# Kernel tuning notes

Hardware: AMD Instinct MI355X
Metric: run time of the kernel (lower is better)

The kernel has to match this reference:

```python
"""Hybrid decoder trunk: parallel gated token mixers (multi-scale causal pooling + forgetting attention)
merged by per-channel sigmoid gates, sandwich RMSNorm, dense SwiGLU channel mixer, and 16 prepended
learned meta tokens.

Inputs:  x (BATCH, SEQ, D_MODEL) float32 plus learned parameters (stacked over DEPTH).
Output:  (BATCH, SEQ, D_MODEL) residual stream after DEPTH layers, meta tokens dropped.
"""
import math
import jax, jax.numpy as jnp
from jax import lax
import numpy as np

D_MODEL = 1024
BATCH = 4
SEQ = 8192
DEPTH = 4

META_TOKENS = 16
POOL_WIDTH = D_MODEL
POOL_WINDOWS = (2, 4, 8, 16)
POOL_GROUPS = len(POOL_WINDOWS)
POOL_GROUP_DIM = POOL_WIDTH // POOL_GROUPS
N_HEADS = 16
HEAD_DIM = 64
ATTN_WIDTH = N_HEADS * HEAD_DIM
Q_BLOCK = 128
ATTN_PAD = (-META_TOKENS) % Q_BLOCK
D_FF = int(math.ceil(8 * D_MODEL / 3 / 256) * 256)
RMS_EPS = 1e-6
NEG_INF = -1e30
SPLIT_SIZES = (POOL_WIDTH, ATTN_WIDTH, ATTN_WIDTH, ATTN_WIDTH, N_HEADS, D_MODEL, D_MODEL)
SPLIT_POINTS = tuple(int(v) for v in np.cumsum(SPLIT_SIZES)[:-1])
N_IN = int(sum(SPLIT_SIZES))


def rms_norm(x, g):
    xf = x.astype(jnp.float32)
    y = xf * lax.rsqrt(jnp.mean(xf * xf, axis=-1, keepdims=True) + RMS_EPS)
    return (y * g.astype(jnp.float32)).astype(x.dtype)


def multiscale_pool(u, w_pool, scale):
    """u: (B, T, POOL_WIDTH). Group g takes the causal trailing mean over POOL_WINDOWS[g] positions
    (cumulative-sum form, clipped at the sequence start) minus the token itself, then a per-group
    linear map; the concatenated groups are scaled per channel. Returns (B, T, D_MODEL)."""
    B, T, _ = u.shape
    ug = u.reshape(B, T, POOL_GROUPS, POOL_GROUP_DIM)
    c0 = jnp.concatenate(
        [jnp.zeros((B, 1, POOL_GROUPS, POOL_GROUP_DIM), jnp.float32),
         jnp.cumsum(ug.astype(jnp.float32), axis=1)], axis=1)
    pos1 = jnp.arange(1, T + 1)
    outs = []
    for g, w in enumerate(POOL_WINDOWS):
        lag_idx = jnp.maximum(pos1 - w, 0)
        window_sum = c0[:, 1:, g] - jnp.take(c0[:, :, g], lag_idx, axis=1)
        count = jnp.minimum(pos1, w).astype(jnp.float32)[None, :, None]
        diff = (window_sum / count).astype(u.dtype) - ug[:, :, g]
        outs.append(jnp.einsum('btc,cd->btd', diff, w_pool[g]))
    return jnp.concatenate(outs, axis=-1) * scale


def forgetting_attention(q, k, v, log_f):
    """q, k, v: (B, T, H, Dh); log_f: (B, T, H) log forget gates.
    logit[t, s] = q_t.k_s / sqrt(Dh) + sum_{s<j<=t} log f_j for s <= t. Queries swept in 128-blocks."""
    B, T, H, Dh = q.shape
    pad4 = ((0, 0), (ATTN_PAD, 0), (0, 0), (0, 0))
    q = jnp.pad(q, pad4)
    k = jnp.pad(k, pad4)
    v = jnp.pad(v, pad4)
    F = jnp.cumsum(jnp.pad(log_f.astype(jnp.float32), ((0, 0), (ATTN_PAD, 0), (0, 0))), axis=1)
    L = T + ATTN_PAD
    n_blocks = L // Q_BLOCK
    key_pos = jnp.arange(L)
    key_valid = key_pos >= ATTN_PAD
    F_k = jnp.transpose(F, (0, 2, 1))[:, :, None, :]
    scale = 1.0 / math.sqrt(Dh)

    def block(i):
        start = i * Q_BLOCK
        qb = lax.dynamic_slice_in_dim(q, start, Q_BLOCK, axis=1)
        Fq = lax.dynamic_slice_in_dim(F, start, Q_BLOCK, axis=1)
        s = jnp.einsum('bqhd,bkhd->bhqk', qb, k, preferred_element_type=jnp.float32) * scale
        s = s + jnp.transpose(Fq, (0, 2, 1))[:, :, :, None] - F_k
        q_pos = start + jnp.arange(Q_BLOCK)
        mask = (key_pos[None, :] <= q_pos[:, None]) & key_valid[None, :]
        s = jnp.where(mask[None, None], s, NEG_INF)
        p = jax.nn.softmax(s, axis=-1)
        return jnp.einsum('bhqk,bkhd->bqhd', p.astype(v.dtype), v)

    out = lax.map(block, jnp.arange(n_blocks))
    out = jnp.transpose(out, (1, 0, 2, 3, 4)).reshape(B, L, H, Dh)
    return out[:, ATTN_PAD:]


def setup_inputs(seed: int = 0) -> dict:
    key = jax.random.key(seed)
    ks = jax.random.split(key, 16)
    f32 = jnp.float32
    nrm = lambda k, shape, s: jax.random.normal(k, shape, f32) * s
    gain = lambda k: 1.0 + 0.05 * jax.random.normal(k, (DEPTH, D_MODEL), f32)
    return {
        "x": jax.random.normal(ks[0], (BATCH, SEQ, D_MODEL), f32),
        "meta_tokens": nrm(ks[1], (META_TOKENS, D_MODEL), 1.0),
        "norm_mix_pre": gain(ks[2]),
        "norm_mix_post": gain(ks[3]),
        "norm_ffn_pre": gain(ks[4]),
        "norm_ffn_post": gain(ks[5]),
        "w_in": nrm(ks[6], (DEPTH, D_MODEL, N_IN), D_MODEL ** -0.5),
        "b_forget": jax.random.uniform(ks[7], (DEPTH, N_HEADS), f32, 1.0, 4.0),
        "w_pool": nrm(ks[8], (DEPTH, POOL_GROUPS, POOL_GROUP_DIM, POOL_GROUP_DIM), POOL_GROUP_DIM ** -0.5),
        "pool_scale": 1.0 + 0.05 * jax.random.normal(ks[9], (DEPTH, D_MODEL), f32),
        "w_out": nrm(ks[10], (DEPTH, D_MODEL, D_MODEL), D_MODEL ** -0.5),
        "w_ffn_gate": nrm(ks[11], (DEPTH, D_MODEL, D_FF), D_MODEL ** -0.5),
        "w_ffn_up": nrm(ks[12], (DEPTH, D_MODEL, D_FF), D_MODEL ** -0.5),
        "w_ffn_down": nrm(ks[13], (DEPTH, D_FF, D_MODEL), D_FF ** -0.5),
    }


def reference(x, meta_tokens, norm_mix_pre, norm_mix_post, norm_ffn_pre, norm_ffn_post,
              w_in, b_forget, w_pool, pool_scale, w_out, w_ffn_gate, w_ffn_up, w_ffn_down):
    B = x.shape[0]
    meta = jnp.broadcast_to(meta_tokens[None].astype(x.dtype), (B, META_TOKENS, D_MODEL))
    h_res = jnp.concatenate([meta, x], axis=1)
    T = h_res.shape[1]
    for l in range(DEPTH):
        h = rms_norm(h_res, norm_mix_pre[l])
        proj = jnp.einsum('btd,dn->btn', h, w_in[l])
        u_pool, q, k, v, f_logit, g_pool, g_attn = jnp.split(proj, SPLIT_POINTS, axis=-1)
        y_pool = multiscale_pool(u_pool, w_pool[l], pool_scale[l])
        log_f = jax.nn.log_sigmoid(f_logit.astype(jnp.float32) + b_forget[l].astype(jnp.float32))
        y_attn = forgetting_attention(
            q.reshape(B, T, N_HEADS, HEAD_DIM), k.reshape(B, T, N_HEADS, HEAD_DIM),
            v.reshape(B, T, N_HEADS, HEAD_DIM), log_f).reshape(B, T, ATTN_WIDTH)
        merged = jax.nn.sigmoid(g_pool) * y_pool + jax.nn.sigmoid(g_attn) * y_attn
        mix_out = jnp.einsum('btd,de->bte', merged, w_out[l])
        h_res = h_res + rms_norm(mix_out, norm_mix_post[l])
        h = rms_norm(h_res, norm_ffn_pre[l])
        ff = jax.nn.silu(jnp.einsum('btd,df->btf', h, w_ffn_gate[l])) * jnp.einsum('btd,df->btf', h, w_ffn_up[l])
        ff_out = jnp.einsum('btf,fd->btd', ff, w_ffn_down[l])
        h_res = h_res + rms_norm(ff_out, norm_ffn_post[l])
    return h_res[:, META_TOKENS:]
```

## Files before the change

### kernel.hip

```cpp
#include <hip/hip_runtime.h>
#include <hip/hip_cooperative_groups.h>
#include <cstdio>
#include <cstdint>
namespace cg = cooperative_groups;

#define LAS __attribute__((address_space(3)))
__device__ __forceinline__ int tid_opaque() { int t = threadIdx.x; asm volatile("" : "+v"(t)); return t; }
typedef unsigned short bf16_t;
typedef short bf16x8 __attribute__((ext_vector_type(8)));
typedef short s16x4 __attribute__((ext_vector_type(4)));
typedef float f32x4 __attribute__((ext_vector_type(4)));
typedef float f32x2 __attribute__((ext_vector_type(2)));
typedef float f32x16 __attribute__((ext_vector_type(16)));
typedef unsigned u32x4 __attribute__((ext_vector_type(4)));
typedef unsigned u32x2 __attribute__((ext_vector_type(2)));
typedef __bf16 bf16x2_t __attribute__((ext_vector_type(2)));

constexpr int NB = 4, SEQ = 8192, META = 16, TT = SEQ + META, DM = 1024, NH = 16, HD = 64, DFF = 2816, DEPTH = 4;
constexpr int MREAL = NB * TT;
constexpr int MP = 33024;
constexpr int MM = NB * SEQ;
constexpr int NIN_SRC = 6160;
constexpr int NIN = 6400;
constexpr int NGU = 2 * DFF;
constexpr float RMS_EPS = 1e-6f;
constexpr float LOG2E = 1.4426950408889634f;
constexpr float C2 = 0.125f * LOG2E;
constexpr float NEGBIG = -1e30f;
__device__ __forceinline__ int compact_row(int b, int t) { return t < META ? MM + b * META + t : b * SEQ + (t - META); }

constexpr size_t MiB = 1u << 20;
constexpr size_t WS_CTL = 0;
constexpr size_t WS_LOGF = 1 * MiB;
constexpr size_t WS_FB = 4 * MiB;
constexpr size_t WS_RSTD = 7 * MiB;
constexpr size_t WS_WIN = 8 * MiB;
constexpr size_t WS_WOUT = 21 * MiB;
constexpr size_t WS_WGU = 23 * MiB;
constexpr size_t WS_WDN = 34 * MiB;
constexpr size_t SLOT = 65 * MiB;
constexpr size_t WS_HB = 40 * MiB;
constexpr size_t WS_Z = WS_HB + SLOT;
constexpr size_t WS_V = WS_Z + 3 * SLOT;
constexpr size_t WS_MIX = WS_V;
constexpr size_t WS_FF = WS_Z;
constexpr size_t WS_END = WS_Z + 6 * SLOT;
static_assert((size_t)MP * DM * 2 <= SLOT, "slot");
static_assert((size_t)MP * DFF * 2 <= 3 * SLOT, "ff overlay");
static_assert((size_t)NIN * DM * 2 <= 13 * MiB && (size_t)NGU * DM * 2 <= 11 * MiB && (size_t)DM * DFF * 2 <= 6 * MiB, "weights");

#ifndef PROBE_A_REPS
#define PROBE_A_REPS 1
#endif
#ifndef PROBE_C_REPS
#define PROBE_C_REPS 1
#endif
#ifndef PROBE_D_REPS
#define PROBE_D_REPS 1
#endif
#ifndef PROBE_E_REPS
#define PROBE_E_REPS 1
#endif
#ifndef PROBE_GEMM_REPS
#define PROBE_GEMM_REPS 1
#endif
#ifndef PROBE_ATT_REPS
#define PROBE_ATT_REPS 1
#endif
#ifndef PROBE_S_REPS
#define PROBE_S_REPS 1
#endif
#ifndef PROBE_CONV_REPS
#define PROBE_CONV_REPS 1
#endif
#ifndef PROBE_NORM_DRY
#define PROBE_NORM_DRY 0
#endif
#ifndef PROBE_SYNC_REPS
#define PROBE_SYNC_REPS 1
#endif
#define GSYNC() do { _Pragma("unroll 1") for (int rep_ = 0; rep_ < PROBE_SYNC_REPS; ++rep_) xcd_barrier((unsigned*)(params_opaque()->ws + WS_CTL) + CW_BAR, (volatile LAS unsigned*)(lds + LDS_XB)); } while (0)
constexpr int LDS_BYTES = 147456;
constexpr int LDS_BF = 139264;

namespace pg8 {
constexpr int BM = 256, BK = 64, HALF = 128, HTB = HALF * BK * 2, STAGE_BYTES = 8 * HTB, NXCD = 8, WGM = 4;
__host__ __device__ __forceinline__ int lds_byte(int r, int c) { const int st = (r >> 4) * 2 + (c >> 5), rr = r & 15, cc = c & 31, ob = rr * 64 + cc * 2; return st * 1024 + (ob ^ (((ob >> 9) & 1) << 5)); }
__host__ __device__ __forceinline__ void stage_rc(int b, int& R, int& C) { const int st = b / 1024, sb = b % 1024, swz = sb ^ (((sb >> 9) & 1) << 5); R = (st >> 1) * 16 + swz / 64; C = (st & 1) * 32 + (swz % 64) / 2; }
__host__ __device__ __forceinline__ int perm32(int rho) { const int n = rho >> 4, i = rho & 15; return 8 * (i >> 2) + 4 * n + (i & 3); }
struct Unit { int pm, pn; };
struct Gemm { const bf16_t* A; const bf16_t* Bt; int M, N, K; };
struct StaticOrder {
    int nM, nN, nwg, G, c;
    __device__ void init(int M, int N, int G_, int c_) { nM = M / BM; nN = N / BM; nwg = nM * nN; G = G_; c = c_; }
    __device__ bool next(int i, Unit& u) const {
        const long L = (long)i * G + c; if (L >= nwg) return false;
        int wgid = (int)L; { const int q = nwg / NXCD, r = nwg % NXCD, xcd = wgid % NXCD, off = wgid / NXCD; wgid = (xcd < r ? xcd * (q + 1) : r * (q + 1) + (xcd - r) * q) + off; }
        const int nig = WGM * nN, gid = wgid / nig, fm = gid * WGM, gsz = (nM - fm) < WGM ? (nM - fm) : WGM;
        u.pm = fm + ((wgid % nig) % gsz); u.pn = (wgid % nig) / gsz; return true;
    }
    __device__ __forceinline__ void a_ready(const Unit&) const {}
    __device__ __forceinline__ void done(const Unit&) const {}
};
__device__ __forceinline__ unsigned cvt_pk_bf16(float lo, float hi) { typedef float f2_ __attribute__((ext_vector_type(2))); typedef __bf16 b2_ __attribute__((ext_vector_type(2))); f2_ v = {lo, hi}; b2_ b = __builtin_convertvector(v, b2_); return __builtin_bit_cast(unsigned, b); }
__device__ __forceinline__ float sigmoidf_(float x) { return __builtin_amdgcn_rcpf(1.0f + __builtin_amdgcn_exp2f(-x * LOG2E)); }

struct EpiPlain {
    static constexpr bool PERM = true, AFTER_DRAIN = false;
    bf16_t* O; int ldc;
    __device__ __forceinline__ void operator()(const f32x4 (&acc)[2][2][4][2], const Unit& u, int wr, int wc, int fr, int fq) const {
        const int row0 = u.pm * BM + wr * 64 + fr; const int col0 = u.pn * BM + wc * 32 + 8 * fq;
#pragma unroll
        for (int ai = 0; ai < 2; ++ai)
#pragma unroll
            for (int m = 0; m < 4; ++m) { bf16_t* rowp = O + (size_t)(row0 + ai * HALF + m * 16) * ldc + col0;
#pragma unroll
                for (int bj = 0; bj < 2; ++bj) { const f32x4 v0 = acc[ai][bj][m][0], v1 = acc[ai][bj][m][1];
                    u32x4 w; w.x = cvt_pk_bf16(v0[0], v0[1]); w.y = cvt_pk_bf16(v0[2], v0[3]); w.z = cvt_pk_bf16(v1[0], v1[1]); w.w = cvt_pk_bf16(v1[2], v1[3]);
                    *(u32x4*)(rowp + bj * HALF) = w; } }
    }
};
struct EpiIn {
    static constexpr bool PERM = true, AFTER_DRAIN = false;
    bf16_t* Z; LAS const float* bfor; const float* rstd;
    __device__ __forceinline__ void operator()(const f32x4 (&acc)[2][2][4][2], const Unit& u, int wr, int wc, int fr, int fq) const {
        const int row0 = u.pm * BM + wr * 64 + fr + META * ((u.pm >> 5) + 1);
        if (u.pn < 24) {
            const int kind = u.pn >> 2; bf16_t* base = Z + (size_t)kind * (SLOT / 2); const int col0 = (u.pn & 3) * BM + wc * 32 + 8 * fq;
#pragma unroll
            for (int ai = 0; ai < 2; ++ai)
#pragma unroll
                for (int m = 0; m < 4; ++m) { bf16_t* rowp = base + (size_t)(row0 + ai * HALF + m * 16) * DM + col0;
                    const float rs = rstd[u.pm * BM + wr * 64 + fr + ai * HALF + m * 16];
#pragma unroll
                    for (int bj = 0; bj < 2; ++bj) { f32x4 v0 = acc[ai][bj][m][0] * rs, v1 = acc[ai][bj][m][1] * rs;
                        if (kind == 1) { v0 = v0 * C2; v1 = v1 * C2; }
                        else if (kind >= 4) {
#pragma unroll
                            for (int i = 0; i < 4; ++i) { v0[i] = sigmoidf_(v0[i]); v1[i] = sigmoidf_(v1[i]); } }
                        u32x4 w; w.x = cvt_pk_bf16(v0[0], v0[1]); w.y = cvt_pk_bf16(v0[2], v0[3]); w.z = cvt_pk_bf16(v1[0], v1[1]); w.w = cvt_pk_bf16(v1[2], v1[3]);
                        *(u32x4*)(rowp + bj * HALF) = w; } }
        } else if (wc == 0 && fq < 2) {
#pragma unroll
            for (int n = 0; n < 2; ++n)
#pragma unroll
                for (int i = 0; i < 4; ++i) { const int col = 8 * fq + 4 * n + i; const float bb = bfor[col];
#pragma unroll
                    for (int ai = 0; ai < 2; ++ai)
#pragma unroll
                        for (int m = 0; m < 4; ++m) { const int row = row0 + ai * HALF + m * 16; const float x = acc[ai][0][m][n][i] * rstd[u.pm * BM + wr * 64 + fr + ai * HALF + m * 16] + bb;
                            const float ls = fminf(x, 0.f) - __logf(1.0f + __expf(-fabsf(x)));
                            ((float*)((unsigned char*)Z - (WS_Z - WS_LOGF)))[(size_t)col * MP + row] = ls; } }
        }
    }
};
struct EpiSwiglu {
    static constexpr bool PERM = true, AFTER_DRAIN = false;
    bf16_t* O; const float* rstd;
    __device__ __forceinline__ void operator()(const f32x4 (&acc)[2][2][4][2], const Unit& u, int wr, int wc, int fr, int fq) const {
        const int row0 = u.pm * BM + wr * 64 + fr; const int col0 = u.pn * HALF + wc * 32 + 8 * fq;
#pragma unroll
        for (int ai = 0; ai < 2; ++ai)
#pragma unroll
            for (int m = 0; m < 4; ++m) { bf16_t* rowp = O + (size_t)(row0 + ai * HALF + m * 16) * DFF + col0;
                f32x4 r0, r1; const float rs = rstd[row0 + ai * HALF + m * 16];
#pragma unroll
                for (int i = 0; i < 4; ++i) { const float g0 = acc[ai][0][m][0][i] * rs, g1 = acc[ai][0][m][1][i] * rs;
                    r0[i] = g0 * sigmoidf_(g0) * (acc[ai][1][m][0][i] * rs); r1[i] = g1 * sigmoidf_(g1) * (acc[ai][1][m][1][i] * rs); }
                u32x4 w; w.x = cvt_pk_bf16(r0[0], r0[1]); w.y = cvt_pk_bf16(r0[2], r0[3]); w.z = cvt_pk_bf16(r1[0], r1[1]); w.w = cvt_pk_bf16(r1[2], r1[3]);
                *(u32x4*)rowp = w; }
    }
};

template <class Epi, class Sched, bool ALIGN_EPI = false>
__device__ __forceinline__ void gemm_phase(LAS unsigned char* lds, const Gemm g, const Sched& S, const Epi& E) {
    const int tid = tid_opaque(), wid = __builtin_amdgcn_readfirstlane(tid >> 6), lane = tid & 63, wr = wid >> 2, wc = wid & 3, fr = lane & 15, fq = lane >> 4;
    const int K = g.K, nt = K / BK;
    unsigned voffA[2], voffB[2];
#pragma unroll
    for (int i = 0; i < 2; ++i) { int R, C; stage_rc(tid * 16 + i * 8192, R, C); const int Rb = Epi::PERM ? ((R & ~31) + perm32(R & 31)) : R;
        voffA[i] = (unsigned)(R * K + C) * 2u; voffB[i] = (unsigned)(Rb * K + C) * 2u; }
    const size_t kstep = (size_t)(BK * 2);
    const size_t hstep = (size_t)HALF * K * 2;
    const size_t tstep = 2 * hstep;
    const unsigned ldsw = (unsigned)wid * 1024u;
    const int aoff = lds_byte(wr * 64 + fr, fq * 8), boff = lds_byte(wc * 32 + fr, fq * 8);
#define PG8_SA(b, h) (((b) * 2 + (h)) * HTB)
#define PG8_SB(b, h) ((4 + (b) * 2 + (h)) * HTB)
#define PG8_STAGE(bufoff, gbase, voff) do { _Pragma("unroll") for (int _i = 0; _i < 2; ++_i) \
        __builtin_amdgcn_global_load_lds((const unsigned*)((const char*)(gbase) + (voff)[_i]), (LAS unsigned*)(lds + (bufoff) + ldsw + _i * 8192), 16, 0, 0); } while (0)
#define PG8_LDA(dst, b, h) do { _Pragma("unroll") for (int m = 0; m < 4; ++m) _Pragma("unroll") for (int k = 0; k < 2; ++k) dst[m][k] = *(const LAS bf16x8*)(lds + PG8_SA(b, h) + aoff + m * 2048 + k * 1024); } while (0)
#define PG8_LDB(dst, b, h) do { _Pragma("unroll") for (int n = 0; n < 2; ++n) _Pragma("unroll") for (int k = 0; k < 2; ++k) dst[n][k] = *(const LAS bf16x8*)(lds + PG8_SB(b, h) + boff + n * 2048 + k * 1024); } while (0)
#define PG8_MMA(ai, bj, At, Bt) do { __builtin_amdgcn_s_setprio(1); _Pragma("unroll") for (int m = 0; m < 4; ++m) _Pragma("unroll") for (int n = 0; n < 2; ++n) _Pragma("unroll") for (int k = 0; k < 2; ++k) \
        acc[ai][bj][m][n] = __builtin_amdgcn_mfma_f32_16x16x32_bf16(Bt[n][k], At[m][k], acc[ai][bj][m][n], 0, 0, 0); __builtin_amdgcn_s_setprio(0); } while (0)
#define PG8_WAIT_V(n) asm volatile("s_waitcnt vmcnt(" #n ")" ::: "memory")
#define PG8_WAIT_L(n) asm volatile("s_waitcnt lgkmcnt(" #n ")" ::: "memory")
#define PG8_BAR __builtin_amdgcn_s_barrier()
#define PG8_SCHED __builtin_amdgcn_sched_barrier(0)
    Unit cur, nxt; int ui = 0;
    if (!S.next(0, cur)) return;
    f32x4 acc[2][2][4][2];
    float zf = 0.f; asm volatile("" : "+v"(zf));
#pragma unroll
    for (int a = 0; a < 2; ++a)
#pragma unroll
// ... 30 lines not shown
        }
        if constexpr (ALIGN_EPI) { if (wr == 0) PG8_BAR; }
        E(acc, cur, wr, wc, fr, fq); S.done(cur);
        if (!has_next) break;
#pragma unroll
        for (int a = 0; a < 2; ++a)
#pragma unroll
            for (int b = 0; b < 2; ++b)
#pragma unroll
                for (int m = 0; m < 4; ++m)
#pragma unroll
                    for (int n = 0; n < 2; ++n) acc[a][b][m][n] = (f32x4){zf, zf, zf, zf};
        cur = nxt; cA = nA; cB = nB; ++ui;
        if constexpr (ALIGN_EPI) { if (wr == 1) PG8_BAR; }
    }
    PG8_WAIT_V(0);
    if constexpr (!ALIGN_EPI) { if (wr == 0) PG8_BAR; }
    PG8_BAR;
#undef PG8_SA
#undef PG8_SB
#undef PG8_STAGE
#undef PG8_LDA
#undef PG8_LDB
#undef PG8_MMA
#undef PG8_WAIT_V
#undef PG8_WAIT_L
#undef PG8_BAR
#undef PG8_SCHED
}
}

__device__ __forceinline__ unsigned f2bf(float f) { unsigned u = __builtin_bit_cast(unsigned, f); return (u + 0x7fffu + ((u >> 16) & 1u)) >> 16; }
__device__ __forceinline__ unsigned pk2(float lo, float hi) { f32x2 v = {lo, hi}; bf16x2_t b = __builtin_convertvector(v, bf16x2_t); return __builtin_bit_cast(unsigned, b); }
__device__ __forceinline__ float bf_lo(unsigned w) { return __builtin_bit_cast(float, w << 16); }
__device__ __forceinline__ float bf_hi(unsigned w) { return __builtin_bit_cast(float, w & 0xffff0000u); }
__device__ __forceinline__ float wave_sum(float v) {
#pragma unroll
    for (int o = 1; o < 64; o <<= 1) v += __shfl_xor(v, o);
    return v;
}
__device__ __forceinline__ unsigned cvtpk_s(float lo, float hi) { f32x2 v = {lo, hi}; bf16x2_t b = __builtin_convertvector(v, bf16x2_t); return __builtin_bit_cast(unsigned, b); }

struct Params {
    const float* x; const float* meta; const float* n_mix_pre; const float* n_mix_post; const float* n_ffn_pre; const float* n_ffn_post;
    const float* w_in; const float* b_forget; const float* w_pool; const float* pool_scale; const float* w_out; const float* w_gate; const float* w_up; const float* w_down;
    float* out; unsigned char* ws;
};
typedef const __attribute__((address_space(4))) Params* KP;
__device__ __forceinline__ KP params_opaque() { KP q = (KP)__builtin_amdgcn_kernarg_segment_ptr(); asm volatile("" : "+s"(q)); return q; }


namespace sk {
struct EpiInM {
    bf16_t* Z; LAS const float* bfor; const float* rstd;
    static constexpr int NBB = 1;
    __device__ __forceinline__ int nunits() const { return 6144 / 16 + 1; }
    __device__ __forceinline__ int brow(int u, int nb) const { return 16 * u; }
    __device__ __forceinline__ void operator()(const f32x4 (&a)[1], int u, int rb, int fr, int fq) const {
        const int n0 = 16 * u; const size_t nrow = (size_t)rb * TT + fr;
        const float rs = rstd[MM + 16 * rb + fr];
        if (n0 < 6144) { const int kind = n0 >> 10; f32x4 v = a[0] * rs;
            if (kind == 1) v = v * C2; else if (kind >= 4) { v[0] = pg8::sigmoidf_(v[0]); v[1] = pg8::sigmoidf_(v[1]); v[2] = pg8::sigmoidf_(v[2]); v[3] = pg8::sigmoidf_(v[3]); }
            *(u32x2*)(Z + (size_t)kind * (SLOT / 2) + nrow * DM + (n0 & 1023) + 4 * fq) = (u32x2){pg8::cvt_pk_bf16(v[0], v[1]), pg8::cvt_pk_bf16(v[2], v[3])};
        } else {
#pragma unroll
            for (int i = 0; i < 4; ++i) { const int col = 4 * fq + i; const float x = a[0][i] * rs + bfor[col]; const float ls = fminf(x, 0.f) - __logf(1.0f + __expf(-fabsf(x)));
                ((float*)((unsigned char*)Z - (WS_Z - WS_LOGF)))[(size_t)col * MP + nrow] = ls; }
        }
    }
};
struct EpiPlainM {
    bf16_t* O;
    static constexpr int NBB = 1;
    __device__ __forceinline__ int nunits() const { return DM / 16; }
    __device__ __forceinline__ int brow(int u, int nb) const { return 16 * u; }
    __device__ __forceinline__ void operator()(const f32x4 (&a)[1], int u, int rb, int fr, int fq) const {
        *(u32x2*)(O + (size_t)(MM + 16 * rb + fr) * DM + 16 * u + 4 * fq) = (u32x2){pg8::cvt_pk_bf16(a[0][0], a[0][1]), pg8::cvt_pk_bf16(a[0][2], a[0][3])};
    }
};
struct EpiSwigluM {
    bf16_t* O; const float* rstd;
    static constexpr int NBB = 2;
    __device__ __forceinline__ int nunits() const { return DFF / 16; }
    __device__ __forceinline__ int brow(int u, int nb) const { const int ch = 16 * u; return (ch >> 7) * 256 + nb * 128 + (ch & 127); }
    __device__ __forceinline__ void operator()(const f32x4 (&a)[2], int u, int rb, int fr, int fq) const {
        f32x4 r;
        const float rs = rstd[MM + 16 * rb + fr];
#pragma unroll
        for (int i = 0; i < 4; ++i) { const float g = a[0][i] * rs; r[i] = g * pg8::sigmoidf_(g) * (a[1][i] * rs); }
        *(u32x2*)(O + (size_t)(MM + 16 * rb + fr) * DFF + 16 * u + 4 * fq) = (u32x2){pg8::cvt_pk_bf16(r[0], r[1]), pg8::cvt_pk_bf16(r[2], r[3])};
    }
};
template <int K, class Epi>
__device__ __forceinline__ void phase(LAS unsigned char* lds, const bf16_t* A, const bf16_t* Bt, const Epi& E, int ubase, int ustride) {
    if ((int)blockIdx.x < ubase) return;
    constexpr int NBB = Epi::NBB;
    const int tid = tid_opaque(), lane = tid & 63, fr = lane & 15, fq = lane >> 4; const int wave = __builtin_amdgcn_readfirstlane(tid >> 6);
    constexpr int ksteps = K / 256;
    LAS f32x4* red = (LAS f32x4*)lds;
    const int nu = E.nunits();
    for (int u = (int)blockIdx.x - ubase; u < nu; u += ustride) {
        f32x4 acc[NBB][4];
#pragma unroll
        for (int nb = 0; nb < NBB; ++nb)
#pragma unroll
            for (int rb = 0; rb < 4; ++rb) acc[nb][rb] = (f32x4){0.f, 0.f, 0.f, 0.f};
        const bf16_t* ap = A + (size_t)fr * K + wave * ksteps * 32 + 8 * fq;
        const bf16_t* bp0 = Bt + (size_t)(E.brow(u, 0) + fr) * K + wave * ksteps * 32 + 8 * fq;
        const bf16_t* bp1 = Bt + (size_t)(E.brow(u, NBB - 1) + fr) * K + wave * ksteps * 32 + 8 * fq;
#pragma unroll
        for (int st = 0; st < ksteps; ++st) {
            const bf16x8 b0 = *(const bf16x8*)(bp0 + 32 * st); bf16x8 b1; if (NBB == 2) b1 = *(const bf16x8*)(bp1 + 32 * st);
#pragma unroll
            for (int rb = 0; rb < 4; ++rb) { const bf16x8 a = *(const bf16x8*)(ap + (size_t)(16 * rb) * K + 32 * st);
                acc[0][rb] = __builtin_amdgcn_mfma_f32_16x16x32_bf16(b0, a, acc[0][rb], 0, 0, 0);
                if (NBB == 2) acc[NBB - 1][rb] = __builtin_amdgcn_mfma_f32_16x16x32_bf16(b1, a, acc[NBB - 1][rb], 0, 0, 0); }
        }
        __syncthreads();
#pragma unroll
        for (int nb = 0; nb < NBB; ++nb)
#pragma unroll
            for (int rb = 0; rb < 4; ++rb) red[(wave * (NBB * 4) + nb * 4 + rb) * 64 + lane] = acc[nb][rb];
        __syncthreads();
// ... 307 lines not shown
            if (64 * j + 63 > qw0) {
                const int kbase = 64 * j + 4 * hi;
#pragma unroll
                for (int r = 0; r < 16; ++r) { const int kv = kbase + (r & 3) + 8 * (r >> 2); if (kv > qabs) p0[r] = NEGBIG; if (kv + 32 > qabs) p1[r] = NEGBIG; }
            }
            float ta = max3f(p0[0], p0[1], p1[0]), tb = max3f(p0[2], p0[3], p1[1]); ta = max3f(ta, p1[2], p1[3]);
#pragma unroll
            for (int r = 4; r < 16; r += 4) { ta = max3f(ta, p0[r], p0[r + 1]); tb = max3f(tb, p0[r + 2], p0[r + 3]); ta = max3f(ta, p1[r], p1[r + 1]); tb = max3f(tb, p1[r + 2], p1[r + 3]); }
            float tmax = max2f(ta, tb);
            { auto rr_ = __builtin_amdgcn_permlane32_swap(__float_as_uint(tmax), __float_as_uint(tmax), false, false);
              tmax = max2f(__uint_as_float(rr_[0]), __uint_as_float(rr_[1])); }
            const bool grow = __any(tmax > m + 8.0f);
            if (grow) {
                const float mn = max2f(m, tmax); const float alpha = __builtin_amdgcn_exp2f(m - mn); m = mn; l *= alpha;
                if (hi == 0) wsf[r32] = alpha;
            }
            p0 = p0 - m; p1 = p1 - m;
#pragma unroll
            for (int r = 0; r < 16; ++r) { p0[r] = __builtin_amdgcn_exp2f(p0[r]); p1[r] = __builtin_amdgcn_exp2f(p1[r]); }
            { const f32x16 ps = p0 + p1;
              l += ((ps[0] + ps[1]) + (ps[2] + ps[3])) + ((ps[4] + ps[5]) + (ps[6] + ps[7])) + (((ps[8] + ps[9]) + (ps[10] + ps[11])) + ((ps[12] + ps[13]) + (ps[14] + ps[15]))); }
            u32x4 pw0, pw1, pw2, pw3;
            pw0 = (u32x4){cvtpk_s(p0[0], p0[1]), cvtpk_s(p0[2], p0[3]), cvtpk_s(p0[4], p0[5]), cvtpk_s(p0[6], p0[7])};
            pw1 = (u32x4){cvtpk_s(p0[8], p0[9]), cvtpk_s(p0[10], p0[11]), cvtpk_s(p0[12], p0[13]), cvtpk_s(p0[14], p0[15])};
            pw2 = (u32x4){cvtpk_s(p1[0], p1[1]), cvtpk_s(p1[2], p1[3]), cvtpk_s(p1[4], p1[5]), cvtpk_s(p1[6], p1[7])};
            pw3 = (u32x4){cvtpk_s(p1[8], p1[9]), cvtpk_s(p1[10], p1[11]), cvtpk_s(p1[12], p1[13]), cvtpk_s(p1[14], p1[15])};
            if (grow) {
#pragma unroll
                for (int g = 0; g < 4; ++g) { const f32x4 a = *(const LAS f32x4*)(wsf + 8 * g + 4 * hi);
                    o0[4 * g] *= a.x; o0[4 * g + 1] *= a.y; o0[4 * g + 2] *= a.z; o0[4 * g + 3] *= a.w; o1[4 * g] *= a.x; o1[4 * g + 1] *= a.y; o1[4 * g + 2] *= a.z; o1[4 * g + 3] *= a.w; }
            }
            const LAS unsigned char* vp = Vb + ((lane >> 4) & 1) * 32 + (lane & 3) * 8 + (4 * hi + ((lane & 15) >> 2)) * 64;
#define ATT_PV(OD, D0, KS, PW) do { const s16x4 lo_ = vtr(vp + (D0) * 4096 + (KS) * 1024), hi_ = vtr(vp + (D0) * 4096 + (KS) * 1024 + 512); \
                const bf16x8 vf_ = (bf16x8){lo_[0], lo_[1], lo_[2], lo_[3], hi_[0], hi_[1], hi_[2], hi_[3]}; \
                OD = __builtin_amdgcn_mfma_f32_32x32x16_bf16(__builtin_bit_cast(bf16x8, PW), vf_, OD, 0, 0, 0); } while (0)
            ATT_PV(o0, 0, 0, pw0); ATT_PV(o1, 1, 0, pw0); ATT_PV(o0, 0, 1, pw1); ATT_PV(o1, 1, 1, pw1);
            ATT_PV(o0, 0, 2, pw2); ATT_PV(o1, 1, 2, pw2); ATT_PV(o0, 0, 3, pw3); ATT_PV(o1, 1, 3, pw3);
#undef ATT_PV
        }
        if (more) { const int nb = (cur ^ 1) * 16384;
            if (half == 0) { *(LAS u32x4*)(shm + nb + stoff) = kreg;  *(LAS u32x4*)(shm + nb + 8192 + stoff) = vreg;  if (tid < 64) ((LAS float*)(shm + L_B + (cur ^ 1) * 256))[tid] = breg; }
            else           { *(LAS u32x4*)(shm + nb + stoff) = kreg2; *(LAS u32x4*)(shm + nb + 8192 + stoff) = vreg2; if (tid < 64) ((LAS float*)(shm + L_B + (cur ^ 1) * 256))[tid] = breg2; } }
        __syncthreads();
      }
    }
    if (wact) {
        l += __shfl_xor(l, 32);
        if (hi == 0) wsf[r32] = 1.0f / l;
        float rli[16];
#pragma unroll
        for (int g = 0; g < 4; ++g) { const f32x4 a = *(const LAS f32x4*)(wsf + 8 * g + 4 * hi); rli[4 * g] = a.x; rli[4 * g + 1] = a.y; rli[4 * g + 2] = a.z; rli[4 * g + 3] = a.w; }
        LAS bf16_t* stg = (LAS bf16_t*)(shm + L_OST + wid * 4096);
#pragma unroll
        for (int r = 0; r < 16; ++r) { const int orow = crow(r, hi); stg[orow * 64 + r32] = (bf16_t)pk2(o0[r] * rli[r], 0.f); stg[orow * 64 + 32 + r32] = (bf16_t)pk2(o1[r] * rli[r], 0.f); }
        asm volatile("s_waitcnt lgkmcnt(0)" ::: "memory");
#pragma unroll
        for (int i = 0; i < 4; ++i) { const int row = i * 8 + (lane >> 3), ch = lane & 7; const int grow = qw0 + row;
            const u32x4 ov = *(const LAS u32x4*)(stg + row * 64 + ch * 8);
            if (grow <= lastq && dostore) { const size_t off = (rowbase + grow) * DM + h * HD + ch * 8; const size_t moff = (size_t)compact_row(b, grow) * DM + h * HD + ch * 8;
                const u32x4 mg = *(const u32x4*)(MRG + moff), sg = *(const u32x4*)(SGA + off); u32x4 w;
                w.x = pk2(bf_lo(mg.x) + bf_lo(sg.x) * bf_lo(ov.x), bf_hi(mg.x) + bf_hi(sg.x) * bf_hi(ov.x));
                w.y = pk2(bf_lo(mg.y) + bf_lo(sg.y) * bf_lo(ov.y), bf_hi(mg.y) + bf_hi(sg.y) * bf_hi(ov.y));
                w.z = pk2(bf_lo(mg.z) + bf_lo(sg.z) * bf_lo(ov.z), bf_hi(mg.z) + bf_hi(sg.z) * bf_hi(ov.z));
                w.w = pk2(bf_lo(mg.w) + bf_lo(sg.w) * bf_lo(ov.w), bf_hi(mg.w) + bf_hi(sg.w) * bf_hi(ov.w));
                *(u32x4*)(MRG + moff) = w; } }
    }
    __syncthreads();
}

__device__ __forceinline__ void attn_phase(KP p, int l, int pass, LAS unsigned char* shm) {
    unsigned* ctr = (unsigned*)(p->ws + WS_CTL) + 64 * (l + DEPTH * pass);
    const bool dostore = (pass == 0);
    const bf16_t* Qg = (const bf16_t*)(p->ws + WS_Z + 1 * SLOT); const bf16_t* Kg = (const bf16_t*)(p->ws + WS_Z + 2 * SLOT); const bf16_t* Vg = (const bf16_t*)(p->ws + WS_Z + 3 * SLOT);
    const bf16_t* SGA = (const bf16_t*)(p->ws + WS_Z + 5 * SLOT); bf16_t* MRG = (bf16_t*)p->out;
    const float* FB = (const float*)(p->ws + WS_FB);
    LAS unsigned* qw = (LAS unsigned*)(shm + L_Q);
    constexpr int NUNITS = 64 * 33;
    unsigned nxt = 0u;
    if (threadIdx.x == 0) nxt = __hip_atomic_fetch_add(ctr, 1u, __ATOMIC_RELAXED, __HIP_MEMORY_SCOPE_AGENT);
    for (;;) {
        if (threadIdx.x == 0) *qw = nxt;
        __syncthreads();
        const int idx = (int)*qw;
        __syncthreads();
        if (threadIdx.x == 0) nxt = __hip_atomic_fetch_add(ctr, 1u, __ATOMIC_RELAXED, __HIP_MEMORY_SCOPE_AGENT);
        if (idx >= NUNITS) {
            const int ci = idx - NUNITS;
            if (pass != 0 || ci >= conv_count(l + 1, true) * PROBE_CONV_REPS) break;
            conv_wg_item(p, l + 1, l, ci % conv_count(l + 1, true), shm);
            continue; }
        const int qb = 32 - idx / 64, bh = idx % 64;
        const int q0 = qb == 0 ? 0 : META + 256 * (qb - 1), nrows = qb == 0 ? META : 256;
        const unsigned* nt = (const unsigned*)(p->ws + WS_CTL) + CW_NORM + ((l * NB + (bh >> 4)) * 2) * NH + (bh & 15);
        const float qn2 = __builtin_bit_cast(float, nt[0]), kn2 = __builtin_bit_cast(float, nt[NH]);
        const float skipB = 38.0f + 2.0f * sqrtf(qn2) * sqrtf(kn2) * 1.001f;
        attn_unit(bh >> 4, bh & 15, q0, nrows, Qg, Kg, Vg, SGA, MRG, FB + (size_t)bh * TT, skipB, dostore, shm);
    }
}
}


#define XB_TMO      128
#define XB_XCNT(j)  (256  + 64 * (j))
#define XB_XSUB(j)  (1280 + 64 * (j))
#define XB_XGEN(j)  (2304 + 64 * (j))
#define XB_TOP      3328
#define XB_TOPGEN   3392
// ... 27 lines not shown
    nloc = mine > 0u ? mine : 1u; nx = cnt > 0u ? cnt : 1u;
}
__device__ __forceinline__ void xcd_barrier(unsigned* bar, volatile LAS unsigned* st) {
    asm volatile("s_waitcnt vmcnt(0)" ::: "memory");
    __syncthreads();
    if (threadIdx.x == 0) {
        const unsigned x = xb_xcc_id();
        __builtin_amdgcn_s_waitcnt(0);
        unsigned nloc = st[0], nx = st[1];
        if (nloc == 0u) { xcd_barrier_complete(bar, x, nloc, nx); st[0] = nloc; st[1] = nx; }
        const unsigned old = xb_add(&bar[XB_XSUB(x)], 1u);
        const unsigned gen = old / nloc;
        if (old + 1u == (gen + 1u) * nloc) {
            __builtin_amdgcn_fence(__ATOMIC_RELEASE, "agent");
            asm volatile("s_waitcnt vmcnt(0)" ::: "memory");
            const unsigned og = xb_add(&bar[XB_TOP], 1u);
            const unsigned tg = og / nx;
            if (og + 1u == (tg + 1u) * nx) xb_add(&bar[XB_TOPGEN], 1u);
            else XB_SPIN(xb_ld(&bar[XB_TOPGEN]) == tg, bar);
            __builtin_amdgcn_fence(__ATOMIC_ACQUIRE, "agent");
            xb_add(&bar[XB_XGEN(x)], 1u);
            asm volatile("s_waitcnt vmcnt(0)" ::: "memory");
        } else {
            XB_SPIN(xb_ld(&bar[XB_XGEN(x)]) == gen, bar);
            __builtin_amdgcn_fence(__ATOMIC_ACQUIRE, "agent");
            asm volatile("s_waitcnt vmcnt(0)" ::: "memory");
        }
    }
    __syncthreads();
}

__global__ void __launch_bounds__(512, 2) mega_fwd(Params p_unused) {
    extern __shared__ __attribute__((aligned(16))) unsigned char lds_raw[];
    LAS unsigned char* lds = (LAS unsigned char*)lds_raw;
    cg::grid_group grid = cg::this_grid();
    { unsigned* ctl0 = (unsigned*)(params_opaque()->ws + WS_CTL);
      if (threadIdx.x == 0) { ((volatile LAS unsigned*)(lds + LDS_XB))[0] = 0u; ((volatile LAS unsigned*)(lds + LDS_XB))[1] = 0u; }
      if (blockIdx.x == 0) { unsigned zz = 0u; asm volatile("" : "+v"(zz));
          for (int i = (int)threadIdx.x; i < (int)(CTL_ZERO_BYTES / 4); i += 512) ctl0[i] = zz; } }
    __syncthreads();

    { KP p = params_opaque();
      for (int ci = blockIdx.x; ci < CV_Z + CV_IN8; ci += gridDim.x) conv_wg_item(p, 0, 0, ci, lds);
      norm_pass<0>(p, nullptr);
    }
    grid.sync();
    { unsigned* barw = (unsigned*)(params_opaque()->ws + WS_CTL) + CW_BAR; const unsigned xcc = xb_xcc_id();
      if (threadIdx.x == 0) (void)xb_add(barw + XB_XCNT(xcc), 1u); }

#pragma unroll 1
    for (int l = 0; l < DEPTH; ++l) {
        { KP p = params_opaque(); unsigned char* ws = p->ws;
          pg8::Gemm g{(const bf16_t*)(ws + WS_HB), (const bf16_t*)(ws + WS_WIN), MM, NIN, DM}; pg8::StaticOrder S; S.init(MM, NIN, (int)gridDim.x, (int)blockIdx.x);
          { const int t = tid_opaque(); if (t < NH) ((LAS float*)(lds + LDS_BF))[t] = p->b_forget[l * NH + t]; }
          __syncthreads();
          { sk::EpiInM EM{(bf16_t*)(ws + WS_Z), (LAS const float*)(lds + LDS_BF), (const float*)(ws + WS_RSTD)}; sk::phase<DM>(lds, (const bf16_t*)(ws + WS_HB) + (size_t)MM * DM, (const bf16_t*)(ws + WS_WIN), EM, (int)gridDim.x / 2, (int)gridDim.x - (int)gridDim.x / 2); }
          pg8::EpiIn E{(bf16_t*)(ws + WS_Z), (LAS const float*)(lds + LDS_BF), (const float*)(ws + WS_RSTD)};
          _Pragma("unroll 1") for (int rep = 0; rep < PROBE_GEMM_REPS * PROBE_A_REPS; ++rep) pg8::gemm_phase<pg8::EpiIn, pg8::StaticOrder, true>(lds, g, S, E); }
        GSYNC();
        { KP p = params_opaque();
          _Pragma("unroll 1") for (int rep = 0; rep < PROBE_S_REPS; ++rep) {
          { const int sb = (gridDim.x == 256u) ? 192 : 0;
            if ((int)blockIdx.x >= sb && (int)blockIdx.x < sb + 64) scan_unit(p, (int)blockIdx.x - sb, lds); }
          qknorm_phase(p, l, lds);
          poolgate_phase(p, l); } }
        GSYNC();
        { KP p = params_opaque(); _Pragma("unroll 1") for (int pass = 0; pass < PROBE_ATT_REPS; ++pass) att::attn_phase(p, l, pass, lds); }
        GSYNC();
        { KP p = params_opaque(); unsigned char* ws = p->ws;
          { sk::EpiPlainM EM{(bf16_t*)(ws + WS_MIX)}; sk::phase<DM>(lds, (const bf16_t*)p->out + (size_t)MM * DM, (const bf16_t*)(ws + WS_WOUT), EM, 0, (int)gridDim.x); }
          pg8::Gemm g{(const bf16_t*)p->out, (const bf16_t*)(ws + WS_WOUT), MM, DM, DM}; pg8::StaticOrder S; S.init(MM, DM, (int)gridDim.x, (int)blockIdx.x);
          pg8::EpiPlain E{(bf16_t*)(ws + WS_MIX), DM};
          _Pragma("unroll 1") for (int rep = 0; rep < PROBE_GEMM_REPS * PROBE_C_REPS; ++rep) pg8::gemm_phase<pg8::EpiPlain, pg8::StaticOrder, true>(lds, g, S, E); }
        GSYNC();
        { KP p = params_opaque(); _Pragma("unroll 1") for (int rep = 0; rep < PROBE_NORM_DRY; ++rep) norm_pass<1, true>(p, p->n_mix_post + l * DM);
          norm_pass<1>(p, p->n_mix_post + l * DM); }
        GSYNC();
        { KP p = params_opaque(); unsigned char* ws = p->ws;
          { sk::EpiSwigluM EM{(bf16_t*)(ws + WS_FF), (const float*)(ws + WS_RSTD)}; sk::phase<DM>(lds, (const bf16_t*)(ws + WS_HB) + (size_t)MM * DM, (const bf16_t*)(ws + WS_WGU), EM, 0, (int)gridDim.x); }
          pg8::Gemm g{(const bf16_t*)(ws + WS_HB), (const bf16_t*)(ws + WS_WGU), MM, NGU, DM}; pg8::StaticOrder S; S.init(MM, NGU, (int)gridDim.x, (int)blockIdx.x);
          pg8::EpiSwiglu E{(bf16_t*)(ws + WS_FF), (const float*)(ws + WS_RSTD)};
          _Pragma("unroll 1") for (int rep = 0; rep < PROBE_GEMM_REPS * PROBE_D_REPS; ++rep) pg8::gemm_phase<pg8::EpiSwiglu, pg8::StaticOrder, true>(lds, g, S, E); }
        GSYNC();
        { KP p = params_opaque(); unsigned char* ws = p->ws;
          { sk::EpiPlainM EM{(bf16_t*)(ws + WS_MIX)}; sk::phase<DFF>(lds, (const bf16_t*)(ws + WS_FF) + (size_t)MM * DFF, (const bf16_t*)(ws + WS_WDN), EM, 0, (int)gridDim.x); }
          pg8::Gemm g{(const bf16_t*)(ws + WS_FF), (const bf16_t*)(ws + WS_WDN), MM, DM, DFF}; pg8::StaticOrder S; S.init(MM, DM, (int)gridDim.x, (int)blockIdx.x);
          pg8::EpiPlain E{(bf16_t*)(ws + WS_MIX), DM};
          _Pragma("unroll 1") for (int rep = 0; rep < PROBE_GEMM_REPS * PROBE_E_REPS; ++rep) pg8::gemm_phase<pg8::EpiPlain, pg8::StaticOrder, true>(lds, g, S, E); }
        GSYNC();
        { KP p = params_opaque();
          if (l + 1 < DEPTH) norm_pass<1>(p, p->n_ffn_post + l * DM); else norm_pass<2>(p, p->n_ffn_post + l * DM); }
        if (l + 1 < DEPTH) GSYNC();
    }
}

extern "C" void kernel_launch(void* const* d_in, const int* in_sizes, int n_in, void* d_out, int out_size, void* d_ws, size_t ws_size, hipStream_t stream) {
    static int grid_blocks = 0;
    if (grid_blocks == 0) {
        if (n_in != 14 || ws_size < WS_END) { fprintf(stderr, "kernel_launch: unexpected n_in %d or ws_size %zu (< %zu)\n", n_in, ws_size, (size_t)WS_END); grid_blocks = -1; return; }
        int dev = 0, cus = 0, per_cu = 0;
        hipGetDevice(&dev);
        hipDeviceGetAttribute(&cus, hipDeviceAttributeMultiprocessorCount, dev);
        if (hipFuncSetAttribute((const void*)mega_fwd, hipFuncAttributeMaxDynamicSharedMemorySize, LDS_BYTES) != hipSuccess) { fprintf(stderr, "kernel_launch: hipFuncSetAttribute failed\n"); grid_blocks = -1; return; }
        hipOccupancyMaxActiveBlocksPerMultiprocessor(&per_cu, (const void*)mega_fwd, 512, LDS_BYTES);
        if (per_cu < 1) per_cu = 1;
        grid_blocks = cus * per_cu;
        (void)hipGetLastError();
    }
    if (grid_blocks < 0) return;
    Params p{};
    p.x = (const float*)d_in[0]; p.meta = (const float*)d_in[1]; p.n_mix_pre = (const float*)d_in[2]; p.n_mix_post = (const float*)d_in[3];
    p.n_ffn_pre = (const float*)d_in[4]; p.n_ffn_post = (const float*)d_in[5]; p.w_in = (const float*)d_in[6]; p.b_forget = (const float*)d_in[7];
    p.w_pool = (const float*)d_in[8]; p.pool_scale = (const float*)d_in[9]; p.w_out = (const float*)d_in[10]; p.w_gate = (const float*)d_in[11];
    p.w_up = (const float*)d_in[12]; p.w_down = (const float*)d_in[13];
    p.out = (float*)d_out; p.ws = (unsigned char*)d_ws;
    void* args[] = {&p};
// ... 4 lines not shown
```

Baseline: 6.039 ms.

## Split forget-gate projection out of the input GEMM into a dedicated MFMA pass

```diff
diff --git a/kernel.hip b/kernel.hip
--- a/kernel.hip
+++ b/kernel.hip
@@ -21,7 +21,7 @@
 constexpr int MP = 33024;
 constexpr int MM = NB * SEQ;
 constexpr int NIN_SRC = 6160;
-constexpr int NIN = 6400;
+constexpr int NIN = 6144;
 constexpr int NGU = 2 * DFF;
 constexpr float RMS_EPS = 1e-6f;
 constexpr float LOG2E = 1.4426950408889634f;
@@ -47,7 +47,7 @@
 constexpr size_t WS_END = WS_Z + 6 * SLOT;
 static_assert((size_t)MP * DM * 2 <= SLOT, "slot");
 static_assert((size_t)MP * DFF * 2 <= 3 * SLOT, "ff overlay");
-static_assert((size_t)NIN * DM * 2 <= 13 * MiB && (size_t)NGU * DM * 2 <= 11 * MiB && (size_t)DM * DFF * 2 <= 6 * MiB, "weights");
+static_assert((size_t)(NIN + 32) * DM * 2 <= 13 * MiB && (size_t)NGU * DM * 2 <= 11 * MiB && (size_t)DM * DFF * 2 <= 6 * MiB, "weights");
 
 #ifndef PROBE_A_REPS
 #define PROBE_A_REPS 1
@@ -122,10 +122,10 @@
 };
 struct EpiIn {
     static constexpr bool PERM = true, AFTER_DRAIN = false;
-    bf16_t* Z; LAS const float* bfor; const float* rstd;
+    bf16_t* Z; const float* rstd;
     __device__ __forceinline__ void operator()(const f32x4 (&acc)[2][2][4][2], const Unit& u, int wr, int wc, int fr, int fq) const {
         const int row0 = u.pm * BM + wr * 64 + fr + META * ((u.pm >> 5) + 1);
-        if (u.pn < 24) {
+        {
             const int kind = u.pn >> 2; bf16_t* base = Z + (size_t)kind * (SLOT / 2); const int col0 = (u.pn & 3) * BM + wc * 32 + 8 * fq;
 #pragma unroll
             for (int ai = 0; ai < 2; ++ai)
@@ -140,17 +140,6 @@
                             for (int i = 0; i < 4; ++i) { v0[i] = sigmoidf_(v0[i]); v1[i] = sigmoidf_(v1[i]); } }
                         u32x4 w; w.x = cvt_pk_bf16(v0[0], v0[1]); w.y = cvt_pk_bf16(v0[2], v0[3]); w.z = cvt_pk_bf16(v1[0], v1[1]); w.w = cvt_pk_bf16(v1[2], v1[3]);
                         *(u32x4*)(rowp + bj * HALF) = w; } }
-        } else if (wc == 0 && fq < 2) {
-#pragma unroll
-            for (int n = 0; n < 2; ++n)
-#pragma unroll
-                for (int i = 0; i < 4; ++i) { const int col = 8 * fq + 4 * n + i; const float bb = bfor[col];
-#pragma unroll
-                    for (int ai = 0; ai < 2; ++ai)
-#pragma unroll
-                        for (int m = 0; m < 4; ++m) { const int row = row0 + ai * HALF + m * 16; const float x = acc[ai][0][m][n][i] * rstd[u.pm * BM + wr * 64 + fr + ai * HALF + m * 16] + bb;
-                            const float ls = fminf(x, 0.f) - __logf(1.0f + __expf(-fabsf(x)));
-                            ((float*)((unsigned char*)Z - (WS_Z - WS_LOGF)))[(size_t)col * MP + row] = ls; } }
         }
     }
 };
@@ -287,23 +276,34 @@
 
 namespace sk {
 struct EpiInM {
-    bf16_t* Z; LAS const float* bfor; const float* rstd;
+    bf16_t* Z; const float* rstd;
     static constexpr int NBB = 1;
-    __device__ __forceinline__ int nunits() const { return 6144 / 16 + 1; }
+    __device__ __forceinline__ int nunits() const { return NIN / 16; }
     __device__ __forceinline__ int brow(int u, int nb) const { return 16 * u; }
     __device__ __forceinline__ void operator()(const f32x4 (&a)[1], int u, int rb, int fr, int fq) const {
         const int n0 = 16 * u; const size_t nrow = (size_t)rb * TT + fr;
         const float rs = rstd[MM + 16 * rb + fr];
-        if (n0 < 6144) { const int kind = n0 >> 10; f32x4 v = a[0] * rs;
-            if (kind == 1) v = v * C2; else if (kind >= 4) { v[0] = pg8::sigmoidf_(v[0]); v[1] = pg8::sigmoidf_(v[1]); v[2] = pg8::sigmoidf_(v[2]); v[3] = pg8::sigmoidf_(v[3]); }
-            *(u32x2*)(Z + (size_t)kind * (SLOT / 2) + nrow * DM + (n0 & 1023) + 4 * fq) = (u32x2){pg8::cvt_pk_bf16(v[0], v[1]), pg8::cvt_pk_bf16(v[2], v[3])};
-        } else {
-#pragma unroll
-            for (int i = 0; i < 4; ++i) { const int col = 4 * fq + i; const float x = a[0][i] * rs + bfor[col]; const float ls = fminf(x, 0.f) - __logf(1.0f + __expf(-fabsf(x)));
-                ((float*)((unsigned char*)Z - (WS_Z - WS_LOGF)))[(size_t)col * MP + nrow] = ls; }
-        }
+        const int kind = n0 >> 10; f32x4 v = a[0] * rs;
+        if (kind == 1) v = v * C2; else if (kind >= 4) { v[0] = pg8::sigmoidf_(v[0]); v[1] = pg8::sigmoidf_(v[1]); v[2] = pg8::sigmoidf_(v[2]); v[3] = pg8::sigmoidf_(v[3]); }
+        *(u32x2*)(Z + (size_t)kind * (SLOT / 2) + nrow * DM + (n0 & 1023) + 4 * fq) = (u32x2){pg8::cvt_pk_bf16(v[0], v[1]), pg8::cvt_pk_bf16(v[2], v[3])};
     }
 };
+__device__ __forceinline__ void forget_phase(const bf16_t* Xp, const bf16_t* Wf  , const float* rstd, const float* bfor, float* logfT) {
+    const int tid = tid_opaque(), lane = tid & 63, fr = lane & 15, fq = lane >> 4; const int wave = __builtin_amdgcn_readfirstlane(tid >> 6);
+    const int NBLK = (MM + NB * META) / 16;
+    for (int blk = blockIdx.x * 8 + wave; blk < NBLK; blk += gridDim.x * 8) {
+        f32x4 acc = (f32x4){0.f, 0.f, 0.f, 0.f};
+        const bf16_t* ap = Xp + (size_t)(16 * blk + fr) * DM + 8 * fq; const bf16_t* bp = Wf + (size_t)fr * DM + 8 * fq;
+#pragma unroll 8
+        for (int st = 0; st < DM / 32; ++st) { const bf16x8 bv = *(const bf16x8*)(bp + 32 * st), av = *(const bf16x8*)(ap + 32 * st);
+            acc = __builtin_amdgcn_mfma_f32_16x16x32_bf16(bv, av, acc, 0, 0, 0); }
+        const int c = 16 * blk + fr; const float rs = rstd[c];
+        const int nrow = c < MM ? c + META * ((c >> 13) + 1) : ((c - MM) >> 4) * TT + ((c - MM) & 15);
+#pragma unroll
+        for (int i = 0; i < 4; ++i) { const int h = 4 * fq + i; const float x = acc[i] * rs + bfor[h];
+            logfT[(size_t)h * MP + nrow] = fminf(x, 0.f) - __logf(1.0f + __expf(-fabsf(x))); }
+    }
+}
 struct EpiPlainM {
     bf16_t* O;
     static constexpr int NBB = 1;
@@ -717,7 +717,7 @@
         for (int g = 0; g < 4; ++g) { const f32x4 a = *(const LAS f32x4*)(wsf + 8 * g + 4 * hi); rli[4 * g] = a.x; rli[4 * g + 1] = a.y; rli[4 * g + 2] = a.z; rli[4 * g + 3] = a.w; }
         LAS bf16_t* stg = (LAS bf16_t*)(shm + L_OST + wid * 4096);
 #pragma unroll
-        for (int r = 0; r < 16; ++r) { const int orow = crow(r, hi); stg[orow * 64 + r32] = (bf16_t)pk2(o0[r] * rli[r], 0.f); stg[orow * 64 + 32 + r32] = (bf16_t)pk2(o1[r] * rli[r], 0.f); }
+        for (int r = 0; r < 16; ++r) { const int orow = crow(r, hi); stg[orow * 64 + r32] = (bf16_t)f2bf(o0[r] * rli[r]); stg[orow * 64 + 32 + r32] = (bf16_t)f2bf(o1[r] * rli[r]); }
         asm volatile("s_waitcnt lgkmcnt(0)" ::: "memory");
 #pragma unroll
         for (int i = 0; i < 4; ++i) { const int row = i * 8 + (lane >> 3), ch = lane & 7; const int grow = qw0 + row;
@@ -851,16 +851,14 @@
     for (int l = 0; l < DEPTH; ++l) {
         { KP p = params_opaque(); unsigned char* ws = p->ws;
           pg8::Gemm g{(const bf16_t*)(ws + WS_HB), (const bf16_t*)(ws + WS_WIN), MM, NIN, DM}; pg8::StaticOrder S; S.init(MM, NIN, (int)gridDim.x, (int)blockIdx.x);
-          { const int t = tid_opaque(); if (t < NH) ((LAS float*)(lds + LDS_BF))[t] = p->b_forget[l * NH + t]; }
-          __syncthreads();
-          { sk::EpiInM EM{(bf16_t*)(ws + WS_Z), (LAS const float*)(lds + LDS_BF), (const float*)(ws + WS_RSTD)}; sk::phase<DM>(lds, (const bf16_t*)(ws + WS_HB) + (size_t)MM * DM, (const bf16_t*)(ws + WS_WIN), EM, (int)gridDim.x / 2, (int)gridDim.x - (int)gridDim.x / 2); }
-          pg8::EpiIn E{(bf16_t*)(ws + WS_Z), (LAS const float*)(lds + LDS_BF), (const float*)(ws + WS_RSTD)};
+          sk::forget_phase((const bf16_t*)(ws + WS_HB), (const bf16_t*)(ws + WS_WIN) + (size_t)NIN * DM, (const float*)(ws + WS_RSTD), p->b_forget + l * NH, (float*)(ws + WS_LOGF));
+          { sk::EpiInM EM{(bf16_t*)(ws + WS_Z), (const float*)(ws + WS_RSTD)}; sk::phase<DM>(lds, (const bf16_t*)(ws + WS_HB) + (size_t)MM * DM, (const bf16_t*)(ws + WS_WIN), EM, 0, (int)gridDim.x); }
+          pg8::EpiIn E{(bf16_t*)(ws + WS_Z), (const float*)(ws + WS_RSTD)};
           _Pragma("unroll 1") for (int rep = 0; rep < PROBE_GEMM_REPS * PROBE_A_REPS; ++rep) pg8::gemm_phase<pg8::EpiIn, pg8::StaticOrder, true>(lds, g, S, E); }
         GSYNC();
         { KP p = params_opaque();
           _Pragma("unroll 1") for (int rep = 0; rep < PROBE_S_REPS; ++rep) {
-          { const int sb = (gridDim.x == 256u) ? 192 : 0;
-            if ((int)blockIdx.x >= sb && (int)blockIdx.x < sb + 64) scan_unit(p, (int)blockIdx.x - sb, lds); }
+          if (blockIdx.x < 64) scan_unit(p, (int)blockIdx.x, lds);
           qknorm_phase(p, l, lds);
           poolgate_phase(p, l); } }
         GSYNC();
```

Result: no change. 6.023 ms (-0.3%).
